# Optimization experiments

Measured on AMD Instinct MI355X. Metric: run time of the kernel, lower is better.

The kernel has to match this reference:

```python
"""Hybrid conditioned decoder trunk: 4 interleaved layers (FoX forgetting attention / chunked causal gMLP),
each followed by a causal depthwise-conv gated FFN; adaLN conditioning on every sub-layer; final RMSNorm.

Inputs:  x (BATCH, SEQ, D_MODEL) float32, c (BATCH, D_MODEL) float32, plus parameters.
Output:  (BATCH, SEQ, D_MODEL)
"""
import jax, jax.numpy as jnp
from jax import lax

D_MODEL = 2048
BATCH = 8
SEQ = 4096
DEPTH = 4

N_MIXERS = 2
N_A = (DEPTH + 1) // 2
N_B = DEPTH // 2
HEAD_DIM = 128
N_HEADS = D_MODEL // HEAD_DIM
Q_BLOCK = 128
CHUNK = 128
D_GM = D_MODEL
GM_GROUP = 128
N_GM_GROUPS = D_GM // GM_GROUP
D_FF = 5504
CONV_W = 3
EPS = 1e-6


def rms_norm(x, g):
    xf = x.astype(jnp.float32)
    y = xf * lax.rsqrt(jnp.mean(xf * xf, axis=-1, keepdims=True) + EPS)
    return (y * g.astype(jnp.float32)).astype(x.dtype)


def modulate(h, shift, scale):
    return h * (1 + scale[:, None, :]) + shift[:, None, :]


def fox_attention(h, w_in, b_f, w_o):
    """Forgetting attention: softmax(q k^T / sqrt(d) + F_t - F_s) v, F = cumsum(log sigmoid(forget logits))."""
    B, S, D = h.shape
    proj = h @ w_in
    q = proj[..., :D].reshape(B, S, N_HEADS, HEAD_DIM).transpose(0, 2, 1, 3)
    k = proj[..., D:2 * D].reshape(B, S, N_HEADS, HEAD_DIM).transpose(0, 2, 1, 3)
    v = proj[..., 2 * D:3 * D].reshape(B, S, N_HEADS, HEAD_DIM).transpose(0, 2, 1, 3)
    f_logit = (proj[..., 3 * D:] + b_f).astype(jnp.float32)
    log_f = jax.nn.log_sigmoid(f_logit)
    F = jnp.cumsum(log_f, axis=1).transpose(0, 2, 1)
    scale = HEAD_DIM ** -0.5
    outs = []
    for i in range(S // Q_BLOCK):
        lo, hi = i * Q_BLOCK, (i + 1) * Q_BLOCK
        qb = q[:, :, lo:hi]
        kb = k[:, :, :hi]
        vb = v[:, :, :hi]
        s = jnp.einsum('bhqd,bhkd->bhqk', qb, kb).astype(jnp.float32) * scale
        s = s + F[:, :, lo:hi, None] - F[:, :, None, :hi]
        q_pos = lo + jnp.arange(Q_BLOCK)
        k_pos = jnp.arange(hi)
        mask = k_pos[None, :] <= q_pos[:, None]
        s = jnp.where(mask, s, -jnp.inf)
        p = jax.nn.softmax(s, axis=-1).astype(v.dtype)
        outs.append(jnp.einsum('bhqk,bhkd->bhqd', p, vb))
    o = jnp.concatenate(outs, axis=2)
    o = o.transpose(0, 2, 1, 3).reshape(B, S, D)
    return o @ w_o


def chunked_gmlp(h, w_in, v_g, w_s, b_s, w_o):
    """gMLP spatial gating within 128-position chunks: u * (W_s v + b), W_s causal lower-triangular per group."""
    B, S, _ = h.shape
    z = jax.nn.gelu(h @ w_in)
    u, v = z[..., :D_GM], z[..., D_GM:]
    v = rms_norm(v, v_g)
    vc = v.reshape(B, S // CHUNK, CHUNK, N_GM_GROUPS, GM_GROUP)
    causal = jnp.tril(jnp.ones((CHUNK, CHUNK), dtype=w_s.dtype))
    w = w_s * causal[None]
    sv = jnp.einsum('gts,bnsgd->bntgd', w, vc)
    sv = sv + b_s.T[None, None, :, :, None]
    gated = u * sv.reshape(B, S, D_GM)
    return gated @ w_o


def conv_ffn(h, w_in, conv_w, conv_b, w_out):
    """Gated MLP with causal depthwise conv (width 3) between up-projection and activation."""
    a = h @ w_in
    S = a.shape[1]
    ap = jnp.pad(a, ((0, 0), (CONV_W - 1, 0), (0, 0)))
    a = (conv_w[0] * ap[:, 0:S] + conv_w[1] * ap[:, 1:S + 1]
         + conv_w[2] * ap[:, 2:S + 2] + conv_b)
    gate, up = a[..., :D_FF], a[..., D_FF:]
    return (jax.nn.silu(gate) * up) @ w_out


def setup_inputs(seed: int = 0) -> dict:
    key = jax.random.key(seed)
    ks = jax.random.split(key, 24)
    f32 = jnp.float32
    nrm = lambda k, shape, s: jax.random.normal(k, shape, f32) * s
    D = D_MODEL
    return {
        "x": nrm(ks[0], (BATCH, SEQ, D), 1.0),
        "c": nrm(ks[1], (BATCH, D), 1.0),
        "mod_w": nrm(ks[2], (DEPTH, D, 6 * D), 0.5 * D ** -0.5),
        "mod_b": nrm(ks[3], (DEPTH, 6 * D), 0.02),
        "mix_norm_g": 1.0 + nrm(ks[4], (DEPTH, D), 0.02),
        "ffn_norm_g": 1.0 + nrm(ks[5], (DEPTH, D), 0.02),
        "attn_w_in": nrm(ks[6], (N_A, D, 3 * D + N_HEADS), D ** -0.5),
        "attn_b_f": jax.random.uniform(ks[7], (N_A, N_HEADS), f32, 1.0, 6.0),
        "attn_w_o": nrm(ks[8], (N_A, D, D), D ** -0.5),
        "gm_w_in": nrm(ks[9], (N_B, D, 2 * D_GM), D ** -0.5),
        "gm_v_g": 1.0 + nrm(ks[10], (N_B, D_GM), 0.02),
        "gm_w_s": nrm(ks[11], (N_B, N_GM_GROUPS, CHUNK, CHUNK), CHUNK ** -0.5),
        "gm_b_s": 1.0 + nrm(ks[12], (N_B, N_GM_GROUPS, CHUNK), 0.1),
        "gm_w_o": nrm(ks[13], (N_B, D_GM, D), D_GM ** -0.5),
        "ffn_w_in": nrm(ks[14], (DEPTH, D, 2 * D_FF), D ** -0.5),
        "ffn_conv_w": nrm(ks[15], (DEPTH, CONV_W, 2 * D_FF), CONV_W ** -0.5),
        "ffn_conv_b": nrm(ks[16], (DEPTH, 2 * D_FF), 0.02),
        "ffn_w_out": nrm(ks[17], (DEPTH, D_FF, D), D_FF ** -0.5),
        "final_g": 1.0 + nrm(ks[18], (D,), 0.02),
    }


def reference(x, c, mod_w, mod_b, mix_norm_g, ffn_norm_g, attn_w_in, attn_b_f, attn_w_o,
              gm_w_in, gm_v_g, gm_w_s, gm_b_s, gm_w_o, ffn_w_in, ffn_conv_w, ffn_conv_b,
              ffn_w_out, final_g):
    c_act = jax.nn.silu(c)
    for i in range(DEPTH):
        mod = c_act @ mod_w[i] + mod_b[i]
        sh1, sc1, g1, sh2, sc2, g2 = jnp.split(mod, 6, axis=-1)
        h = modulate(rms_norm(x, mix_norm_g[i]), sh1, sc1)
        j = i // N_MIXERS
        if i % N_MIXERS == 0:
            y = fox_attention(h, attn_w_in[j], attn_b_f[j], attn_w_o[j])
        else:
            y = chunked_gmlp(h, gm_w_in[j], gm_v_g[j], gm_w_s[j], gm_b_s[j], gm_w_o[j])
        x = x + g1[:, None, :] * y
        h = modulate(rms_norm(x, ffn_norm_g[i]), sh2, sc2)
        x = x + g2[:, None, :] * conv_ffn(h, ffn_w_in[i], ffn_conv_w[i], ffn_conv_b[i], ffn_w_out[i])
    return rms_norm(x, final_g)
```

## Files before the change

kernel.hip:

```cpp
#include <hip/hip_runtime.h>
#include <hip/hip_bf16.h>
#include <cstdio>
#include <cstdint>
__device__ __forceinline__ int ltid() { int t = (int)threadIdx.x; asm volatile("" : "+v"(t)); return t; }
namespace pg8 {
#define PG8_LAS __attribute__((address_space(3)))
typedef unsigned short bf16_t;
typedef short bf16x8 __attribute__((ext_vector_type(8)));
typedef float f32x4 __attribute__((ext_vector_type(4)));
typedef unsigned u32x4 __attribute__((ext_vector_type(4)));
constexpr int BM = 256, BK = 64, HALF = 128, HTB = HALF * BK * 2  , STAGE_BYTES = 8 * HTB, NXCD = 8, WGM = 8;

__host__ __device__ __forceinline__ int lds_byte(int r, int c) { const int st = (r >> 4) * 2 + (c >> 5), rr = r & 15, cc = c & 31, ob = rr * 64 + cc * 2; return st * 1024 + (ob ^ (((ob >> 9) & 1) << 5)); }
__host__ __device__ __forceinline__ void stage_rc(int b, int& R, int& C) { const int st = b / 1024, sb = b % 1024, swz = sb ^ (((sb >> 9) & 1) << 5); R = (st >> 1) * 16 + swz / 64; C = (st & 1) * 32 + (swz % 64) / 2; }
__host__ __device__ __forceinline__ int perm32(int rho) { const int n = rho >> 4, i = rho & 15; return 8 * (i >> 2) + 4 * n + (i & 3); }

struct Unit { int pm, pn; };
struct Gemm { const bf16_t* A; const bf16_t* Bt; int M, N, K; };

struct StaticOrder {
    int nM, nN, nwg, G, c;
    __host__ __device__ void init(int M, int N, int G_, int c_) { nM = M / BM; nN = N / BM; nwg = nM * nN; G = G_; c = c_; }
    __host__ __device__ bool next(int i, Unit& u) const {
        const long L = (long)i * G + c; if (L >= nwg) return false;
        int wgid = (int)L; { const int q = nwg / NXCD, r = nwg % NXCD, xcd = wgid % NXCD, off = wgid / NXCD; wgid = (xcd < r ? xcd * (q + 1) : r * (q + 1) + (xcd - r) * q) + off; }
        const int nig = WGM * nN, gid = wgid / nig, fm = gid * WGM, gsz = (nM - fm) < WGM ? (nM - fm) : WGM;
        u.pm = fm + ((wgid % nig) % gsz); u.pn = (wgid % nig) / gsz; return true;
    }
    __device__ __forceinline__ void a_ready(const Unit&) const {}
    __device__ __forceinline__ void done(const Unit&) const {}
};
__device__ __forceinline__ unsigned cvt_pk_bf16(float lo, float hi) { unsigned r; asm volatile("v_cvt_pk_bf16_f32 %0, %1, %2" : "=v"(r) : "v"(lo), "v"(hi)); return r; }
typedef float f32x2 __attribute__((ext_vector_type(2)));
__device__ __forceinline__ f32x2 gelu_pk(f32x2 v) {
    const f32x2 av = __builtin_elementwise_abs(v), d = av * 0.2316418882f + 1.0f;
    f32x2 t; t.x = __builtin_amdgcn_rcpf(d.x); t.y = __builtin_amdgcn_rcpf(d.y);
    f32x2 q = t * 0.5307027145f + (-0.7265760135f); q = q * t + 0.7107068705f; q = q * t + (-0.142248368f); q = q * t + 0.127414796f; q = q * t;
    const f32x2 s = (v * v) * (-0.72134752044f);
    f32x2 e; e.x = __builtin_amdgcn_exp2f(s.x); e.y = __builtin_amdgcn_exp2f(s.y);
    const f32x2 m = v * (q * e), r = v - m;
    f32x2 o; o.x = v.x < 0.f ? m.x : r.x; o.y = v.y < 0.f ? m.y : r.y; return o;
}

struct RowAffine {
// ... 98 lines not shown
#pragma unroll
        for (int k = 0; k < 8; ++k) { const int ai = k >> 2, m = k & 3, row = row0 + ai * HALF + m * 16; const size_t off = (size_t)row * 2048 + col0; float s = 0.f;
            if (k + 2 < 8) ER_LOAD(k + 2);
            __builtin_amdgcn_sched_barrier(0);
#pragma unroll
            for (int bj = 0; bj < 2; ++bj) { const u32x4 xw = xbuf[k % 3][bj];
                const f32x4 x0 = (f32x4){__builtin_bit_cast(float, xw.x << 16), __builtin_bit_cast(float, xw.x & 0xffff0000u), __builtin_bit_cast(float, xw.y << 16), __builtin_bit_cast(float, xw.y & 0xffff0000u)};
                const f32x4 x1 = (f32x4){__builtin_bit_cast(float, xw.z << 16), __builtin_bit_cast(float, xw.z & 0xffff0000u), __builtin_bit_cast(float, xw.w << 16), __builtin_bit_cast(float, xw.w & 0xffff0000u)};
                const f32x4 o0 = x0 + gv[bj][0] * acc[ai][bj][m][0], o1 = x1 + gv[bj][1] * acc[ai][bj][m][1];
                u32x4 w; w.x = cvt_pk_bf16(o0[0], o0[1]); w.y = cvt_pk_bf16(o0[2], o0[3]); w.z = cvt_pk_bf16(o1[0], o1[1]); w.w = cvt_pk_bf16(o1[2], o1[3]);
                *(u32x4*)(xb + off + bj * HALF) = w;
                if (xg) { const f32x4 y0 = o0 * gs[bj][0], y1 = o1 * gs[bj][1]; u32x4 g; g.x = cvt_pk_bf16(y0[0], y0[1]); g.y = cvt_pk_bf16(y0[2], y0[3]); g.z = cvt_pk_bf16(y1[0], y1[1]); g.w = cvt_pk_bf16(y1[2], y1[3]);
                    *(u32x4*)(xg + off + bj * HALF) = g;
                    s += (o0[0] * o0[0] + o0[1] * o0[1]) + (o0[2] * o0[2] + o0[3] * o0[3]) + (o1[0] * o1[0] + o1[1] * o1[1]) + (o1[2] * o1[2] + o1[3] * o1[3]); } }
            ss[k] = s;
            __builtin_amdgcn_sched_barrier(0); }
#undef ER_LOAD
        if (xg) {
#pragma unroll
            for (int k = 0; k < 8; ++k) ss[k] += __shfl_xor(ss[k], 16);
#pragma unroll
            for (int k = 0; k < 8; ++k) ss[k] += __shfl_xor(ss[k], 32);
            if (fq == 0) {
#pragma unroll
                for (int k = 0; k < 8; ++k) __hip_atomic_fetch_add(rss + row0 + (k >> 2) * HALF + (k & 3) * 16, (unsigned long long)(ss[k] * 1048576.0f), __ATOMIC_RELAXED, __HIP_MEMORY_SCOPE_AGENT); } }
    }
};
__device__ __forceinline__ int f2i(float v) { return __builtin_bit_cast(int, v); }
__device__ __forceinline__ float i2f(int v) { return __builtin_bit_cast(float, v); }
template <int SH> __device__ __forceinline__ float dpp_ror(float v) { return i2f(__builtin_amdgcn_update_dpp(0, f2i(v), 0x120 + SH, 0xf, 0xf, true)); }
template <int SH> __device__ __forceinline__ float dpp_shr_fill(float fill, float cur) { return i2f(__builtin_amdgcn_update_dpp(f2i(fill), f2i(cur), 0x110 + SH, 0xf, 0xf, false)); }
struct EpiConv {
    static constexpr bool PERM = true, AFTER_DRAIN = false;
    bf16_t* ACT; const float* cw; const float* cb; float* HALO; PG8_LAS float* X; RowAffine ra;
    __device__ __forceinline__ void stage(const Unit& u, int p, int wid, int lane) const { ra.stage<true>(u, p, wid, lane); }
    __device__ __forceinline__ void operator()(f32x4 (&acc)[2][2][4][2], const Unit& u, int p, int wr, int wc, int fr, int fq) const {
        const int tcol = wc * 32 + 8 * fq, ch0 = u.pn * 128 + tcol;
        ra.apply(acc, p, wr, wc, fr, fq);
#if defined(MK_KREP) && MK_KREP > 1
#pragma unroll
        for (int ai = 0; ai < 2; ++ai)
#pragma unroll
            for (int bj = 0; bj < 2; ++bj)
#pragma unroll
                for (int m = 0; m < 4; ++m)
#pragma unroll
                    for (int n = 0; n < 2; ++n) acc[ai][bj][m][n] *= (1.0f / MK_KREP);
#endif
        if (fr >= 14) {
#pragma unroll
            for (int ai = 0; ai < 2; ++ai)
#pragma unroll
                for (int bj = 0; bj < 2; ++bj)
#pragma unroll
                    for (int n = 0; n < 2; ++n) *(PG8_LAS f32x4*)(X + (((ai * 2 + wr) * 2 + (fr - 14)) * 256) + bj * 128 + tcol + 4 * n) = acc[ai][bj][3][n];
            if (wr == 1) {
#pragma unroll
                for (int bj = 0; bj < 2; ++bj)
#pragma unroll
                    for (int n = 0; n < 2; ++n) *(f32x4*)(HALO + ((size_t)u.pm * 4 + 2 + (fr - 14)) * 11008 + bj * 5504 + ch0 + 4 * n) = acc[1][bj][3][n]; }
        }
        if (fr < 2 && wr == 0) {
#pragma unroll
            for (int bj = 0; bj < 2; ++bj)
#pragma unroll
                for (int n = 0; n < 2; ++n) *(f32x4*)(HALO + ((size_t)u.pm * 4 + fr) * 11008 + bj * 5504 + ch0 + 4 * n) = acc[0][bj][0][n]; }
        asm volatile("s_waitcnt lgkmcnt(0)" ::: "memory"); __builtin_amdgcn_s_barrier(); asm volatile("" ::: "memory");
#pragma unroll
        for (int bj = 0; bj < 2; ++bj) {
            f32x4 w0[2], w1[2], w2[2], bb[2];
#pragma unroll
            for (int n = 0; n < 2; ++n) { const float* p = cw + bj * 5504 + ch0 + 4 * n; w0[n] = *(const f32x4*)p; w1[n] = *(const f32x4*)(p + 11008); w2[n] = *(const f32x4*)(p + 2 * 11008); bb[n] = *(const f32x4*)(cb + bj * 5504 + ch0 + 4 * n); }
            __builtin_amdgcn_sched_barrier(0);
#pragma unroll
            for (int ai = 0; ai < 2; ++ai) { const int g = ai * 2 + wr;
#pragma unroll
                for (int n = 0; n < 2; ++n) {
                    f32x4 h1 = (f32x4){0.f, 0.f, 0.f, 0.f}, h2 = h1;
                    if (g > 0) { h1 = *(const PG8_LAS f32x4*)(X + (((g - 1) * 2 + 1) * 256) + bj * 128 + tcol + 4 * n); h2 = *(const PG8_LAS f32x4*)(X + (((g - 1) * 2 + (fr & 1)) * 256) + bj * 128 + tcol + 4 * n); }
#pragma unroll
                    for (int m = 3; m >= 0; --m) { const f32x4 x = acc[ai][bj][m][n]; f32x4 r;
#pragma unroll
                        for (int e = 0; e < 4; ++e) { float f1, f2;
                            if (m > 0) { const float xp = acc[ai][bj][m - 1][n][e]; f1 = dpp_ror<1>(xp); f2 = dpp_ror<2>(xp); } else { f1 = h1[e]; f2 = h2[e]; }
                            const float p1 = dpp_shr_fill<1>(f1, x[e]), p2 = dpp_shr_fill<2>(f2, x[e]);
                            r[e] = bb[n][e] + w2[n][e] * x[e] + w1[n][e] * p1 + w0[n][e] * p2; }
                        asm volatile("" : "+v"(r));
                        acc[ai][bj][m][n] = r; }
                    __builtin_amdgcn_sched_barrier(0); } }
        }
        const int row0 = u.pm * BM + wr * 64 + fr;
#pragma unroll
        for (int ai = 0; ai < 2; ++ai)
#pragma unroll
            for (int m = 0; m < 4; ++m) { f32x4 o[2];
#pragma unroll
                for (int n = 0; n < 2; ++n)
#pragma unroll
                    for (int e = 0; e < 4; ++e) { const float gt = acc[ai][0][m][n][e]; o[n][e] = gt * __builtin_amdgcn_rcpf(1.0f + __builtin_amdgcn_exp2f(gt * -1.4426950408889634f)) * acc[ai][1][m][n][e]; }
                u32x4 w; w.x = cvt_pk_bf16(o[0][0], o[0][1]); w.y = cvt_pk_bf16(o[0][2], o[0][3]); w.z = cvt_pk_bf16(o[1][0], o[1][1]); w.w = cvt_pk_bf16(o[1][2], o[1][3]);
                *(u32x4*)(ACT + (size_t)(row0 + ai * HALF + m * 16) * 5504 + ch0) = w; }
    }
};
template <class Epi, class Sched, bool ALIGN_EPI = false, bool SP2 = false, int KREP = 1>
__device__ __forceinline__ void gemm_phase(PG8_LAS unsigned char* lds, const Gemm g, const Sched& S, const Epi& E) {
    const int tid = ltid(), wid = __builtin_amdgcn_readfirstlane(tid >> 6), lane = tid & 63, wr = wid >> 2, wc = wid & 3, fr = lane & 15, fq = lane >> 4;
    const int K = g.K, nt = K / BK;
    unsigned voffA[2], voffB[2];
#pragma unroll
    for (int i = 0; i < 2; ++i) { int R, C; stage_rc(tid * 16 + i * 8192, R, C); const int Rb = Epi::PERM ? ((R & ~31) + perm32(R & 31)) : R;
        voffA[i] = (unsigned)(R * K + C) * 2u; voffB[i] = (unsigned)(Rb * K + C) * 2u; }
    const size_t kstep = (size_t)(BK * 2);
    const size_t hstep = (size_t)HALF * K * 2;
    const size_t tstep = 2 * hstep;
    const unsigned ldsw = (unsigned)wid * 1024u;
    const int aoff = lds_byte(wr * 64 + fr, fq * 8), boff = lds_byte(wc * 32 + fr, fq * 8);
#define PG8_SA(b, h) (((b) * 2 + (h)) * HTB)
#define PG8_SB(b, h) ((4 + (b) * 2 + (h)) * HTB)
#define PG8_STAGE(bufoff, gbase, voff) do { _Pragma("unroll") for (int _i = 0; _i < 2; ++_i) \
        __builtin_amdgcn_global_load_lds((const unsigned*)((const char*)(gbase) + (voff)[_i]), (PG8_LAS unsigned*)(lds + (bufoff) + ldsw + _i * 8192), 16, 0, 0); } while (0)
#define PG8_LDA(dst, b, h) do { _Pragma("unroll") for (int m = 0; m < 4; ++m) _Pragma("unroll") for (int k = 0; k < 2; ++k) dst[m][k] = *(const PG8_LAS bf16x8*)(lds + PG8_SA(b, h) + aoff + m * 2048 + k * 1024); } while (0)
#define PG8_LDB(dst, b, h) do { _Pragma("unroll") for (int n = 0; n < 2; ++n) _Pragma("unroll") for (int k = 0; k < 2; ++k) dst[n][k] = *(const PG8_LAS bf16x8*)(lds + PG8_SB(b, h) + boff + n * 2048 + k * 1024); } while (0)
#define PG8_MMA(ai, bj, At, Bt) do { __builtin_amdgcn_s_setprio(1); _Pragma("unroll") for (int m = 0; m < 4; ++m) _Pragma("unroll") for (int n = 0; n < 2; ++n) _Pragma("unroll") for (int k = 0; k < 2; ++k) \
        acc[ai][bj][m][n] = __builtin_amdgcn_mfma_f32_16x16x32_bf16(Bt[n][k], At[m][k], acc[ai][bj][m][n], 0, 0, 0); __builtin_amdgcn_s_setprio(0); } while (0)
#define PG8_WAIT_V(n) asm volatile("s_waitcnt vmcnt(" #n ")" ::: "memory")
#define PG8_WAIT_L(n) asm volatile("s_waitcnt lgkmcnt(" #n ")" ::: "memory")
#define PG8_BAR __builtin_amdgcn_s_barrier()
#define PG8_SCHED __builtin_amdgcn_sched_barrier(0)
    Unit cur, nxt; int ui = 0;
    if (!S.next(0, cur)) return;
    E.stage(cur, 0, wid, lane);
    f32x4 acc[2][2][4][2];
#pragma unroll
    for (int a = 0; a < 2; ++a)
// ... 298 lines not shown
#pragma unroll
    for (int r = 0; r < 16; ++r) rli[r] = __builtin_amdgcn_rcpf(li_l[crow(r, hi)]);
    TOut* Ow = cur.O + (size_t)(wid * QBLK) * OPITCH;
#pragma unroll
    for (int r = 0; r < 16; ++r) { const int orow = crow(r, hi);
#pragma unroll
        for (int d0 = 0; d0 < 4; ++d0) { const float v = o[d0][r] * rli[r];
            if constexpr (same_t<TOut, float>::v) { Ow[(size_t)orow * OPITCH + d0 * 32 + r32] = v; }
            else { const float vn = __shfl_xor(v, 1);
                   if ((r32 & 1) == 0) *(unsigned*)(Ow + (size_t)orow * OPITCH + d0 * 32 + r32) = cvtpk(v, vn); } } }
    if constexpr (F32) {
#pragma unroll
        for (int d0 = 0; d0 < 8; ++d0) S.qr[d0] = pack8(S.tq[2 * d0], S.tq[2 * d0 + 1]); }
    __syncthreads();
#undef RESC
#undef KBASE
#undef ACT
#undef MASKT
#undef SEAM_K0
#undef HALF_STEP
}
#undef ROW
#undef VMW
#undef VMWN
#undef SLOAD_H
#undef SWRITE_HK
#undef SWRITE_HV
#undef SWRITE_H
#undef SLOAD_F
#undef SWRITE_KF
#undef SWRITE_VF
constexpr int NQB = SQ / QB, NXI = NQB / 2, NITEMS = NXI * B * H;
struct SwaItem { int bh, qb0, qb1; };
__device__ __forceinline__ SwaItem swa_decode(int L) { SwaItem it; it.bh = L / NXI; const int x = L - it.bh * NXI; it.qb0 = x; it.qb1 = NQB - 1 - x; return it; }
template <class TIn, class TOut>
__device__ __forceinline__ BlockRef<TIn, TOut> swa_ref(const SwaItem& it, int pass, const TIn* Q, const TIn* K, const TIn* V, TOut* O, const float* FB) {
    const int qb = pass ? it.qb1 : it.qb0;
    BlockRef<TIn, TOut> r;
    r.Q = Q + ((size_t)it.bh * SQ + (size_t)qb * QB) * D;
    r.O = O + ((size_t)(it.bh / H) * SQ + (size_t)qb * QB) * OPITCH + (it.bh % H) * D;
    r.K = K + (size_t)it.bh * SKV * D; r.V = V + (size_t)it.bh * SKV * D; r.FB = FB + (size_t)it.bh * SKV; r.P0 = qb * QB;
    return r;
}
__device__ __forceinline__ void att_phase(char* lds, const bf16* Q, const bf16* K, const bf16* V, bf16* O, const float* FB, int wg, int nwg) {
    int L = wg; if (L >= NITEMS) return;
    SwaItem it = swa_decode(L); int pass = 0;
    BlockRef<bf16, bf16> cur = swa_ref<bf16, bf16>(it, 0, Q, K, V, O, FB);
    Seam<bf16> S;
    causal_swa_prime<bf16, bf16>(cur, WINDOW, lds, S);
    for (;;) {
        const bool more_pass = pass == 0 && it.qb1 != it.qb0, more_item = L + nwg < NITEMS, last = !more_pass && !more_item;
        SwaItem itn = it; int passn = pass + 1, Ln = L;
        if (!more_pass) { passn = 0; Ln = more_item ? L + nwg : L; itn = swa_decode(Ln); }
        const BlockRef<bf16, bf16> nxt = last ? cur : swa_ref<bf16, bf16>(itn, passn, Q, K, V, O, FB);
        causal_swa_block<bf16, bf16>(cur, nxt, SKV, WINDOW, lds, S);
        if (last) break;
        cur = nxt; it = itn; pass = passn; L = Ln;
    }
}
}
constexpr int DM = 2048, NBATCH = 8, SEQ = 4096, DEPTH = 4, NHEAD = 16, HDIM = 128, DFF = 5504, NFF2 = 2 * DFF, MTOK = NBATCH * SEQ;
constexpr int NQKVF = 3 * DM + NHEAD;
constexpr float EPS = 1e-6f;
constexpr int NWAVES = 8;
#ifndef MK_PER_PHASE
#define MK_PER_PHASE 0
#endif
constexpr size_t MiB = 1u << 20;
constexpr size_t WS_CTL = 0, CTL_ZERO_BYTES = 3 * MiB + 512 * 1024;
constexpr size_t WS_RSS = 1 * MiB;
constexpr size_t WS_VSS = 3 * MiB;
constexpr size_t WS_MOD = 3 * MiB + 512 * 1024;
constexpr size_t WS_SHT = 5 * MiB;
constexpr size_t WS_BIASV = 5 * MiB + 512 * 1024;
constexpr size_t WS_LOGF = 7 * MiB + 512 * 1024;
constexpr size_t WS_FB = 9 * MiB + 512 * 1024;
constexpr size_t WS_WQKV = 12 * MiB;
constexpr size_t WQKV_STRIDE = 25 * MiB / 2;
constexpr size_t WS_WO = 62 * MiB;
constexpr size_t WS_WGI = 78 * MiB;
constexpr size_t WS_WGO = 110 * MiB;
constexpr size_t WS_WF1 = 126 * MiB;
constexpr size_t WS_WF2 = 298 * MiB;
constexpr size_t WS_H = 384 * MiB;
constexpr size_t WS_H2 = 512 * MiB;
constexpr size_t WS_XB = 640 * MiB;
constexpr size_t WS_R = 768 * MiB;
constexpr size_t WS_END = WS_R + 384 * MiB;
constexpr int BV_QKVF = 0, BV_GI = 2 * 8 * NQKVF, BV_F1 = BV_GI + 2 * 8 * 4096;
constexpr int CW_TMO = 0, CW_BAR = 4096;

constexpr int RING_OFF = 0, RING_BYTES = 131072, XCH_OFF = 131072;
constexpr int LDSCTL_OFF = 146432, MISC_OFF = LDSCTL_OFF + 320;
constexpr int LDS_BYTES = 147456;

#define GAS __attribute__((address_space(1)))
#define LAS __attribute__((address_space(3)))
typedef unsigned short bf16;
typedef unsigned v4u __attribute__((ext_vector_type(4)));
typedef unsigned v2u __attribute__((ext_vector_type(2)));
typedef float f32x4 __attribute__((ext_vector_type(4)));
typedef short bf16x8 __attribute__((ext_vector_type(8)));
typedef GAS unsigned gu32;
typedef unsigned long long u64;
constexpr float FIXS = 1048576.0f, FIXI = 1.0f / (1048576.0f * 2048.0f);
__device__ __forceinline__ float rstd_of(u64 v) { return __builtin_amdgcn_rsqf((float)v * FIXI + 1e-6f); }
#define RLX_AGENT __ATOMIC_RELAXED, __HIP_MEMORY_SCOPE_AGENT
#define LDS_WAIT() asm volatile("s_waitcnt lgkmcnt(0)" ::: "memory")
#define VM_WAIT() asm volatile("s_waitcnt vmcnt(0)" ::: "memory")
__device__ __forceinline__ unsigned f2bf(float f) { unsigned u = __builtin_bit_cast(unsigned, f); return (u + 0x7fffu + ((u >> 16) & 1u)) >> 16; }
__device__ __forceinline__ unsigned pk2(float lo, float hi) { return f2bf(lo) | (f2bf(hi) << 16); }
__device__ __forceinline__ float bf2f(unsigned short b) { return __builtin_bit_cast(float, (unsigned)b << 16); }
__device__ __forceinline__ float bflo(unsigned w) { return __builtin_bit_cast(float, w << 16); }
__device__ __forceinline__ float bfhi(unsigned w) { return __builtin_bit_cast(float, w & 0xffff0000u); }
#define XB_TMO      128
#define XB_XCNT(j)  (256  + 64 * (j))
#define XB_XSUB(j)  (1280 + 64 * (j))
#define XB_XGEN(j)  (2304 + 64 * (j))
#define XB_TOP      3328
#define XB_TOPGEN   3392
#define XCD_BAR_WORDS 3456
#define XB_SPIN_CAP (1u << 18)

__device__ __forceinline__ unsigned xb_ld(unsigned* p)              { return __hip_atomic_load((GAS unsigned*)p, __ATOMIC_RELAXED, __HIP_MEMORY_SCOPE_AGENT); }
__device__ __forceinline__ unsigned xb_add(unsigned* p, unsigned v) { return __hip_atomic_fetch_add((GAS unsigned*)p, v, __ATOMIC_RELAXED, __HIP_MEMORY_SCOPE_AGENT); }
__device__ __forceinline__ unsigned xb_xcc_id() { return (unsigned)__builtin_amdgcn_s_getreg((3 << 11) | 20) & 0xFu; }
#define XB_SPIN(cond, bar) do { unsigned _sp = 0; while (cond) { __builtin_amdgcn_s_sleep(1); \
// ... 288 lines not shown
#pragma unroll
            for (int hf = 0; hf < 2; ++hf) { const unsigned a0 = fox::cvtpk(v[8 * hf + 0], v[8 * hf + 1]), a1 = fox::cvtpk(v[8 * hf + 2], v[8 * hf + 3]), b0 = fox::cvtpk(v[8 * hf + 4], v[8 * hf + 5]), b1 = fox::cvtpk(v[8 * hf + 6], v[8 * hf + 7]);
                auto r0 = __builtin_amdgcn_permlane32_swap(a0, b0, false, false); auto r1 = __builtin_amdgcn_permlane32_swap(a1, b1, false, false);
                v4u w; w.x = r0[0]; w.y = r1[0]; w.z = r0[1]; w.w = r1[1];
                op[d0 * 4 + hf * 2] = w; } } }
        __syncthreads();
    }
}
__device__ __forceinline__ float silu1(float v) { return v * __builtin_amdgcn_rcpf(1.0f + __builtin_amdgcn_exp2f(v * -1.4426950408889634f)); }
__device__ __forceinline__ void fix_phase(Frame& F, const float* HALO, const float* cw, const float* cb, bf16* ACT) {
    constexpr int C4 = DFF / 4;
    for (int item = F.bid * (NWAVES * 64) + F.tid; item < (MTOK / 256) * C4; item += F.G * NWAVES * 64) {
        const int pm = item / C4, c4 = (item % C4) * 4; if ((pm & 15) == 0) continue;
        f32x4 r0[2], r1[2];
#pragma unroll
        for (int part = 0; part < 2; ++part) { const int col = part * DFF + c4;
            const f32x4 am2 = *(const GAS f32x4*)(HALO + ((size_t)(pm - 1) * 4 + 2) * NFF2 + col), am1 = *(const GAS f32x4*)(HALO + ((size_t)(pm - 1) * 4 + 3) * NFF2 + col);
            const f32x4 a0 = *(const GAS f32x4*)(HALO + ((size_t)pm * 4 + 0) * NFF2 + col), a1 = *(const GAS f32x4*)(HALO + ((size_t)pm * 4 + 1) * NFF2 + col);
            const f32x4 w0 = *(const GAS f32x4*)(cw + col), w1 = *(const GAS f32x4*)(cw + NFF2 + col), w2 = *(const GAS f32x4*)(cw + 2 * NFF2 + col), b = *(const GAS f32x4*)(cb + col);
            r0[part] = b + w0 * am2 + w1 * am1 + w2 * a0; r1[part] = b + w0 * am1 + w1 * a0 + w2 * a1; }
        v2u o0, o1;
        o0.x = pk2(silu1(r0[0].x) * r0[1].x, silu1(r0[0].y) * r0[1].y); o0.y = pk2(silu1(r0[0].z) * r0[1].z, silu1(r0[0].w) * r0[1].w);
        o1.x = pk2(silu1(r1[0].x) * r1[1].x, silu1(r1[0].y) * r1[1].y); o1.y = pk2(silu1(r1[0].z) * r1[1].z, silu1(r1[0].w) * r1[1].w);
        *(GAS v2u*)(ACT + ((size_t)pm * 256) * DFF + c4) = o0; *(GAS v2u*)(ACT + ((size_t)pm * 256 + 1) * DFF + c4) = o1;
    }
}
constexpr int NPHASE = 2 + 2 * 7 + 2 * 6 + 1;
struct Args { const float* in[19]; float* out; unsigned char* ws; int ph_lo, ph_hi; };
static_assert(sizeof(Args) == 19 * 8 + 8 + 8 + 8, "Args has no padding bytes");
#ifndef MK_EN
#define MK_EN 0xffffffffu
#endif
#define EN(k) (((MK_EN) >> (k)) & 1u)
#ifndef MK_KREP
#define MK_KREP 1
#endif
#ifndef MK_REP
#define MK_REP 0u
#endif
#define REPN(k) ((((MK_REP) >> (k)) & 1u) ? 2 : 1)
#define W_MOD   ((float*)((unsigned char*)F.wsg + WS_MOD))
#define W_H     ((bf16*)((unsigned char*)F.wsg + WS_H))
#define W_Q     ((bf16*)((unsigned char*)F.wsg + WS_R))
#define W_K     ((bf16*)((unsigned char*)F.wsg + WS_R + 128 * MiB))
#define W_V     ((bf16*)((unsigned char*)F.wsg + WS_R + 256 * MiB))
#define W_Z     ((bf16*)((unsigned char*)F.wsg + WS_R))
#define W_ACT   ((bf16*)((unsigned char*)F.wsg + WS_R))
#define W_HALO  ((float*)((unsigned char*)F.wsg + WS_R + 344 * MiB))
#define W_LOGF  ((float*)((unsigned char*)F.wsg + WS_LOGF))
#define W_FB    ((float*)((unsigned char*)F.wsg + WS_FB))
#define W_VSS(n) ((u64*)((unsigned char*)F.wsg + WS_VSS) + (size_t)(n) * MTOK)
#define W_XB    ((bf16*)((unsigned char*)F.wsg + WS_XB))
#define W_H2    ((bf16*)((unsigned char*)F.wsg + WS_H2))
#define W_RSS(n) ((u64*)((unsigned char*)F.wsg + WS_RSS) + (size_t)(n) * MTOK)
#define W_BIASV ((float*)((unsigned char*)F.wsg + WS_BIASV))
#define W_MODI  (W_MOD + (size_t)i * 8 * 12288)
#define XOUT_(k) W_XB
#define XG_(k, p) (p)
__global__ void __launch_bounds__(NWAVES * 64, 2) mega_fwd(Args args) {
    extern __shared__ __attribute__((aligned(16))) unsigned char lds[];
    Frame F;
    F.lds = (LAS unsigned char*)lds; F.ldsg = (char*)lds;
    F.MISC = (volatile LAS unsigned*)(F.lds + MISC_OFF);
    for (int u = threadIdx.x; u < (LDS_BYTES - LDSCTL_OFF) / 4; u += NWAVES * 64) ((LAS unsigned*)(F.lds + LDSCTL_OFF))[u] = 0u;
    __syncthreads();
    if (threadIdx.x == 0) {
        const int G = gridDim.x, bx = blockIdx.x; const unsigned long long kp = (unsigned long long)__builtin_amdgcn_kernarg_segment_ptr(), wp = (unsigned long long)args.ws, op = (unsigned long long)args.out;
        F.MISC[MW_BID] = (unsigned)bx; F.MISC[MW_G] = (unsigned)G; F.MISC[MW_VCU] = (unsigned)((G % 8 == 0) ? (bx % 8) * (G / 8) + bx / 8 : bx);
        F.MISC[MW_INP] = (unsigned)kp; F.MISC[MW_INP_HI] = (unsigned)(kp >> 32); F.MISC[MW_WS] = (unsigned)wp; F.MISC[MW_WS_HI] = (unsigned)(wp >> 32); F.MISC[MW_OUT] = (unsigned)op; F.MISC[MW_OUT_HI] = (unsigned)(op >> 32);
    }
    __syncthreads();
    XcdBarrier bar; bar.bar = (unsigned*)(args.ws + WS_CTL) + CW_BAR; bar.x = 0; bar.st = nullptr;
    if (!MK_PER_PHASE) bar = xcd_barrier_post((unsigned*)(args.ws + WS_CTL) + CW_BAR, F.MISC + 8);
    const int lo = args.ph_lo, hi = args.ph_hi;
    int ph = 0;
#define RUN() (lo <= ph && ph < hi && relaunder(F))
#define SEAM() do { if (!MK_PER_PHASE) { if (lo <= ph && ph + 1 < hi) { relaunder(F); bar.bar = (unsigned*)((unsigned char*)F.wsg + WS_CTL) + CW_BAR; asm volatile("" : "+s"(bar.x)); xcd_barrier(bar); } } ++ph; } while (0)

    if (EN(0) && RUN()) for (int rep_ = 0; rep_ < REPN(0); ++rep_) pro_a_phase(F);
    SEAM();
    if (EN(1) && RUN()) for (int rep_ = 0; rep_ < REPN(1); ++rep_) { pro_b_phase(F); xg0_phase(F, F.in(IN_X), F.in(IN_MIXG), W_MOD + DM, W_H, W_XB, W_RSS(0)); }
    SEAM();
    for (int i = 0; i < DEPTH; ++i) {
        const int j = i >> 1;
        if ((i & 1) == 0) {
            if (EN(3) && RUN()) for (int rep_ = 0; rep_ < REPN(3); ++rep_) {
                const bf16* wq = (const bf16*)((unsigned char*)F.wsg + WS_WQKV) + (size_t)j * WQKV_STRIDE; const float* bvq = W_BIASV + BV_QKVF + (size_t)j * 8 * NQKVF;
                fg_phase(F, W_H, wq + (size_t)6144 * DM, F.in(IN_ABF) + j * 16, W_RSS(2 * i), bvq + 6144, W_LOGF);
                pg8::Gemm g{W_H, wq, MTOK, 6144, DM}; pg8::StaticOrder S; S.init(MTOK, 6144, F.G, F.bid);
                pg8::EpiQKV E{W_Q, (size_t)(64 * MiB), fox::QSCALE, pg8::RowAffine{W_RSS(2 * i), bvq, NQKVF, (LAS float*)(F.lds + XCH_OFF + 8192)}};
                pg8::gemm_phase<pg8::EpiQKV, pg8::StaticOrder, true, true>(F.lds + RING_OFF, g, S, E);
            }
            SEAM();
            if (EN(4) && RUN()) for (int rep_ = 0; rep_ < REPN(4); ++rep_) cum_phase(F, W_LOGF, W_FB);
            SEAM();
            if (EN(5) && RUN()) for (int rep_ = 0; rep_ < REPN(5); ++rep_) fox::att_phase(F.ldsg + RING_OFF, (const fox::bf16*)W_Q, (const fox::bf16*)W_K, (const fox::bf16*)W_V, (fox::bf16*)W_H, W_FB, F.bid, F.G);
            SEAM();
            if (EN(6) && RUN()) for (int rep_ = 0; rep_ < REPN(6); ++rep_) {
                pg8::Gemm g{W_H, (const bf16*)((unsigned char*)F.wsg + WS_WO) + (size_t)j * DM * DM, MTOK, DM, DM}; pg8::StaticOrder S; S.init(MTOK, DM, F.G, F.bid);
                pg8::EpiRes E{XOUT_(6), W_MODI + 2 * DM, 12288, XG_(6, W_H2), F.in(IN_FFNG) + i * DM, W_MODI + 4 * DM, W_RSS(2 * i + 1), (LAS float*)(F.lds + XCH_OFF)};
                pg8::gemm_phase<pg8::EpiRes, pg8::StaticOrder, true, true>(F.lds + RING_OFF, g, S, E);
            }
            SEAM();
        } else {
            if (EN(7) && RUN()) for (int rep_ = 0; rep_ < REPN(7); ++rep_) {
                pg8::Gemm g{W_H, (const bf16*)((unsigned char*)F.wsg + WS_WGI) + (size_t)j * 4096 * DM, MTOK, 4096, DM}; pg8::StaticOrder S; S.init(MTOK, 4096, F.G, F.bid);
                pg8::EpiStore<1> E{W_Z, 4096, pg8::RowAffine{W_RSS(2 * i), W_BIASV + BV_GI + (size_t)j * 8 * 4096, 4096, (LAS float*)(F.lds + XCH_OFF + 8192)}, W_VSS(j)};
                pg8::gemm_phase<pg8::EpiStore<1>, pg8::StaticOrder, true, true>(F.lds + RING_OFF, g, S, E);
            }
            SEAM();
            if (EN(9) && RUN()) for (int rep_ = 0; rep_ < REPN(9); ++rep_) gate_phase(F, W_Z, W_VSS(j), F.in(IN_GVG) + j * DM, F.in(IN_GWS) + (size_t)j * 16 * 128 * 128, F.in(IN_GBS) + j * 16 * 128, W_H);
            SEAM();
            if (EN(10) && RUN()) for (int rep_ = 0; rep_ < REPN(10); ++rep_) {
                pg8::Gemm g{W_H, (const bf16*)((unsigned char*)F.wsg + WS_WGO) + (size_t)j * DM * DM, MTOK, DM, DM}; pg8::StaticOrder S; S.init(MTOK, DM, F.G, F.bid);
                pg8::EpiRes E{XOUT_(10), W_MODI + 2 * DM, 12288, XG_(10, W_H2), F.in(IN_FFNG) + i * DM, W_MODI + 4 * DM, W_RSS(2 * i + 1), (LAS float*)(F.lds + XCH_OFF)};
                pg8::gemm_phase<pg8::EpiRes, pg8::StaticOrder, true, true>(F.lds + RING_OFF, g, S, E);
            }
            SEAM();
        }
        if (EN(11) && RUN()) for (int rep_ = 0; rep_ < REPN(11); ++rep_) {
            pg8::Gemm g{W_H2, (const bf16*)((unsigned char*)F.wsg + WS_WF1) + (size_t)i * NFF2 * DM, MTOK, NFF2, DM}; pg8::StaticOrder S; S.init(MTOK, NFF2, F.G, F.bid);
            pg8::EpiConv E{W_ACT, F.in(IN_FCW) + (size_t)i * 3 * NFF2, F.in(IN_FCB) + (size_t)i * NFF2, W_HALO, (LAS float*)(F.lds + XCH_OFF), pg8::RowAffine{W_RSS(2 * i + 1), W_BIASV + BV_F1 + (size_t)i * 8 * NFF2, NFF2, (LAS float*)(F.lds + XCH_OFF + 8192)}};
            pg8::gemm_phase<pg8::EpiConv, pg8::StaticOrder, true, true, MK_KREP>(F.lds + RING_OFF, g, S, E);
        }
        SEAM();
        if (EN(12) && RUN()) for (int rep_ = 0; rep_ < REPN(12); ++rep_) fix_phase(F, W_HALO, F.in(IN_FCW) + (size_t)i * 3 * NFF2, F.in(IN_FCB) + (size_t)i * NFF2, W_ACT);
        SEAM();
        if (EN(13) && RUN()) for (int rep_ = 0; rep_ < REPN(13); ++rep_) {
            pg8::Gemm g{W_ACT, (const bf16*)((unsigned char*)F.wsg + WS_WF2) + (size_t)i * DM * DFF, MTOK, DM, DFF}; pg8::StaticOrder S; S.init(MTOK, DM, F.G, F.bid);
            const int in_ = i < DEPTH - 1 ? i + 1 : i;
            pg8::EpiRes E{XOUT_(13), W_MODI + 5 * DM, 12288, XG_(13, i < DEPTH - 1 ? W_H : (bf16*)nullptr), F.in(IN_MIXG) + in_ * DM, W_MOD + (size_t)in_ * 8 * 12288 + DM, W_RSS(2 * in_), (LAS float*)(F.lds + XCH_OFF)};
            pg8::gemm_phase<pg8::EpiRes, pg8::StaticOrder, true, true>(F.lds + RING_OFF, g, S, E);
        }
        SEAM();
    }
    if (EN(14) && RUN()) normf_phase(F, W_XB, F.in(IN_FING), (float*)F.outg);
#undef RUN
#undef SEAM
}

extern "C" void kernel_launch(void* const* d_in, const int* in_sizes, int n_in, void* d_out, int out_size, void* d_ws, size_t ws_size, hipStream_t stream) {
    static int grid = 0;
    if (grid == 0) {
        if (n_in != 19 || out_size != MTOK * DM || ws_size < WS_END) { fprintf(stderr, "kernel_launch: unexpected shapes (n_in %d, out %d, ws %zu < %zu)\n", n_in, out_size, ws_size, (size_t)WS_END); grid = -1; return; }
        int dev = 0, cus = 0, per_cu = 0;
        if (hipGetDevice(&dev) != hipSuccess || hipDeviceGetAttribute(&cus, hipDeviceAttributeMultiprocessorCount, dev) != hipSuccess) { grid = -1; return; }
        if (hipFuncSetAttribute((const void*)mega_fwd, hipFuncAttributeMaxDynamicSharedMemorySize, LDS_BYTES) != hipSuccess) { fprintf(stderr, "kernel_launch: hipFuncSetAttribute failed\n"); grid = -1; return; }
        if (hipOccupancyMaxActiveBlocksPerMultiprocessor(&per_cu, (const void*)mega_fwd, NWAVES * 64, LDS_BYTES) != hipSuccess || per_cu < 1) { fprintf(stderr, "kernel_launch: occupancy query says %d\n", per_cu); }
        (void)hipGetLastError();
        grid = cus;
    }
    if (grid < 0) return;
    if (hipMemsetAsync((char*)d_ws + WS_CTL, 0, CTL_ZERO_BYTES, stream) != hipSuccess) return;
    Args a{};
    for (int i = 0; i < 19; ++i) a.in[i] = (const float*)d_in[i];
    a.out = (float*)d_out; a.ws = (unsigned char*)d_ws;
#if MK_PER_PHASE
    for (int p = 0; p < NPHASE; ++p) { a.ph_lo = p; a.ph_hi = p + 1; hipLaunchKernelGGL(mega_fwd, dim3(grid), dim3(NWAVES * 64), LDS_BYTES, stream, a); }
#else
    a.ph_lo = 0; a.ph_hi = NPHASE; hipLaunchKernelGGL(mega_fwd, dim3(grid), dim3(NWAVES * 64), LDS_BYTES, stream, a);
#endif
}
```

Measured before the change: 13.28 ms.

## Stage conv weights in LDS, regroup GEMM tile swizzle, remap attention items to XCDs

Conv epilogue weights and bias are now prefetched into a new LDS region with global_load_lds during the stage step, replacing per-thread global loads inside the epilogue. The epilogue loop is reordered to finish each row half before storing it. The GEMM group width WGM drops from 8 to 4, and attention work items are remapped so each XCD gets a contiguous set of batch-head pairs for L2 locality. LDS usage grows, and new tuning macros are added whose defaults keep existing behaviour.

```diff
diff --git a/kernel.hip b/kernel.hip
--- a/kernel.hip
+++ b/kernel.hip
@@ -9,7 +9,11 @@
 typedef short bf16x8 __attribute__((ext_vector_type(8)));
 typedef float f32x4 __attribute__((ext_vector_type(4)));
 typedef unsigned u32x4 __attribute__((ext_vector_type(4)));
-constexpr int BM = 256, BK = 64, HALF = 128, HTB = HALF * BK * 2  , STAGE_BYTES = 8 * HTB, NXCD = 8, WGM = 8;
+constexpr int BM = 256, BK = 64, HALF = 128, HTB = HALF * BK * 2  , STAGE_BYTES = 8 * HTB, NXCD = 8;
+#ifndef MK_WGM
+#define MK_WGM 4
+#endif
+constexpr int WGM = MK_WGM;
 
 __host__ __device__ __forceinline__ int lds_byte(int r, int c) { const int st = (r >> 4) * 2 + (c >> 5), rr = r & 15, cc = c & 31, ob = rr * 64 + cc * 2; return st * 1024 + (ob ^ (((ob >> 9) & 1) << 5)); }
 __host__ __device__ __forceinline__ void stage_rc(int b, int& R, int& C) { const int st = b / 1024, sb = b % 1024, swz = sb ^ (((sb >> 9) & 1) << 5); R = (st >> 1) * 16 + swz / 64; C = (st & 1) * 32 + (swz % 64) / 2; }
@@ -174,8 +178,10 @@
 template <int SH> __device__ __forceinline__ float dpp_shr_fill(float fill, float cur) { return i2f(__builtin_amdgcn_update_dpp(f2i(fill), f2i(cur), 0x110 + SH, 0xf, 0xf, false)); }
 struct EpiConv {
     static constexpr bool PERM = true, AFTER_DRAIN = false;
-    bf16_t* ACT; const float* cw; const float* cb; float* HALO; PG8_LAS float* X; RowAffine ra;
-    __device__ __forceinline__ void stage(const Unit& u, int p, int wid, int lane) const { ra.stage<true>(u, p, wid, lane); }
+    bf16_t* ACT; const float* cw; const float* cb; float* HALO; PG8_LAS float* X; RowAffine ra; PG8_LAS float* TW;
+    __device__ __forceinline__ void stage(const Unit& u, int p, int wid, int lane) const { ra.stage<true>(u, p, wid, lane);
+        if (wid >= 3 && wid <= 6) { const int k = wid - 3, col = (lane < 32) ? (u.pn * 128 + lane * 4) : (5504 + u.pn * 128 + (lane - 32) * 4);
+            __builtin_amdgcn_global_load_lds((const unsigned*)((k < 3 ? cw + (size_t)k * 11008 : cb) + col), (PG8_LAS unsigned*)(TW + p * 1024 + k * 256), 16, 0, 0); } }
     __device__ __forceinline__ void operator()(f32x4 (&acc)[2][2][4][2], const Unit& u, int p, int wr, int wc, int fr, int fq) const {
         const int tcol = wc * 32 + 8 * fq, ch0 = u.pn * 128 + tcol;
         ra.apply(acc, p, wr, wc, fr, fq);
@@ -208,16 +214,15 @@
 #pragma unroll
                 for (int n = 0; n < 2; ++n) *(f32x4*)(HALO + ((size_t)u.pm * 4 + fr) * 11008 + bj * 5504 + ch0 + 4 * n) = acc[0][bj][0][n]; }
         asm volatile("s_waitcnt lgkmcnt(0)" ::: "memory"); __builtin_amdgcn_s_barrier(); asm volatile("" ::: "memory");
-#pragma unroll
-        for (int bj = 0; bj < 2; ++bj) {
-            f32x4 w0[2], w1[2], w2[2], bb[2];
-#pragma unroll
-            for (int n = 0; n < 2; ++n) { const float* p = cw + bj * 5504 + ch0 + 4 * n; w0[n] = *(const f32x4*)p; w1[n] = *(const f32x4*)(p + 11008); w2[n] = *(const f32x4*)(p + 2 * 11008); bb[n] = *(const f32x4*)(cb + bj * 5504 + ch0 + 4 * n); }
-            __builtin_amdgcn_sched_barrier(0);
-#pragma unroll
-            for (int ai = 0; ai < 2; ++ai) { const int g = ai * 2 + wr;
+        const PG8_LAS float* Tw = TW + p * 1024 + tcol;
+        const int row0 = u.pm * BM + wr * 64 + fr;
+#pragma unroll
+        for (int ai = 0; ai < 2; ++ai) { const int g = ai * 2 + wr;
+#pragma unroll
+            for (int bj = 0; bj < 2; ++bj)
 #pragma unroll
                 for (int n = 0; n < 2; ++n) {
+                    const f32x4 w0 = *(const PG8_LAS f32x4*)(Tw + bj * 128 + 4 * n), w1 = *(const PG8_LAS f32x4*)(Tw + 256 + bj * 128 + 4 * n), w2 = *(const PG8_LAS f32x4*)(Tw + 512 + bj * 128 + 4 * n), bb = *(const PG8_LAS f32x4*)(Tw + 768 + bj * 128 + 4 * n);
                     f32x4 h1 = (f32x4){0.f, 0.f, 0.f, 0.f}, h2 = h1;
                     if (g > 0) { h1 = *(const PG8_LAS f32x4*)(X + (((g - 1) * 2 + 1) * 256) + bj * 128 + tcol + 4 * n); h2 = *(const PG8_LAS f32x4*)(X + (((g - 1) * 2 + (fr & 1)) * 256) + bj * 128 + tcol + 4 * n); }
 #pragma unroll
@@ -226,14 +231,10 @@
                         for (int e = 0; e < 4; ++e) { float f1, f2;
                             if (m > 0) { const float xp = acc[ai][bj][m - 1][n][e]; f1 = dpp_ror<1>(xp); f2 = dpp_ror<2>(xp); } else { f1 = h1[e]; f2 = h2[e]; }
                             const float p1 = dpp_shr_fill<1>(f1, x[e]), p2 = dpp_shr_fill<2>(f2, x[e]);
-                            r[e] = bb[n][e] + w2[n][e] * x[e] + w1[n][e] * p1 + w0[n][e] * p2; }
+                            r[e] = bb[e] + w2[e] * x[e] + w1[e] * p1 + w0[e] * p2; }
                         asm volatile("" : "+v"(r));
                         acc[ai][bj][m][n] = r; }
-                    __builtin_amdgcn_sched_barrier(0); } }
-        }
-        const int row0 = u.pm * BM + wr * 64 + fr;
-#pragma unroll
-        for (int ai = 0; ai < 2; ++ai)
+                    __builtin_amdgcn_sched_barrier(0); }
 #pragma unroll
             for (int m = 0; m < 4; ++m) { f32x4 o[2];
 #pragma unroll
@@ -242,6 +243,7 @@
                     for (int e = 0; e < 4; ++e) { const float gt = acc[ai][0][m][n][e]; o[n][e] = gt * __builtin_amdgcn_rcpf(1.0f + __builtin_amdgcn_exp2f(gt * -1.4426950408889634f)) * acc[ai][1][m][n][e]; }
                 u32x4 w; w.x = cvt_pk_bf16(o[0][0], o[0][1]); w.y = cvt_pk_bf16(o[0][2], o[0][3]); w.z = cvt_pk_bf16(o[1][0], o[1][1]); w.w = cvt_pk_bf16(o[1][2], o[1][3]);
                 *(u32x4*)(ACT + (size_t)(row0 + ai * HALF + m * 16) * 5504 + ch0) = w; }
+            __builtin_amdgcn_sched_barrier(0); }
     }
 };
 template <class Epi, class Sched, bool ALIGN_EPI = false, bool SP2 = false, int KREP = 1>
@@ -606,7 +608,7 @@
 #undef SWRITE_VF
 constexpr int NQB = SQ / QB, NXI = NQB / 2, NITEMS = NXI * B * H;
 struct SwaItem { int bh, qb0, qb1; };
-__device__ __forceinline__ SwaItem swa_decode(int L) { SwaItem it; it.bh = L / NXI; const int x = L - it.bh * NXI; it.qb0 = x; it.qb1 = NQB - 1 - x; return it; }
+__device__ __forceinline__ SwaItem swa_decode(int L) { SwaItem it; const int xcd = L & 7, k = L >> 3; it.bh = (k / NXI) * 8 + xcd; const int x = k % NXI; it.qb0 = x; it.qb1 = NQB - 1 - x; return it; }
 template <class TIn, class TOut>
 __device__ __forceinline__ BlockRef<TIn, TOut> swa_ref(const SwaItem& it, int pass, const TIn* Q, const TIn* K, const TIn* V, TOut* O, const float* FB) {
     const int qb = pass ? it.qb1 : it.qb0;
@@ -665,8 +667,9 @@
 constexpr int CW_TMO = 0, CW_BAR = 4096;
 
 constexpr int RING_OFF = 0, RING_BYTES = 131072, XCH_OFF = 131072;
-constexpr int LDSCTL_OFF = 146432, MISC_OFF = LDSCTL_OFF + 320;
-constexpr int LDS_BYTES = 147456;
+constexpr int CWT_OFF = 131072 + 14336;
+constexpr int LDSCTL_OFF = 155648, MISC_OFF = LDSCTL_OFF + 320;
+constexpr int LDS_BYTES = 159744;
 
 #define GAS __attribute__((address_space(1)))
 #define LAS __attribute__((address_space(3)))
@@ -1021,6 +1024,12 @@
 #define MK_EN 0xffffffffu
 #endif
 #define EN(k) (((MK_EN) >> (k)) & 1u)
+#ifndef MK_SP2
+#define MK_SP2 true
+#endif
+#ifndef MK_BAR2
+#define MK_BAR2 0
+#endif
 #ifndef MK_KREP
 #define MK_KREP 1
 #endif
@@ -1064,7 +1073,7 @@
     const int lo = args.ph_lo, hi = args.ph_hi;
     int ph = 0;
 #define RUN() (lo <= ph && ph < hi && relaunder(F))
-#define SEAM() do { if (!MK_PER_PHASE) { if (lo <= ph && ph + 1 < hi) { relaunder(F); bar.bar = (unsigned*)((unsigned char*)F.wsg + WS_CTL) + CW_BAR; asm volatile("" : "+s"(bar.x)); xcd_barrier(bar); } } ++ph; } while (0)
+#define SEAM() do { if (!MK_PER_PHASE) { if (lo <= ph && ph + 1 < hi) { relaunder(F); bar.bar = (unsigned*)((unsigned char*)F.wsg + WS_CTL) + CW_BAR; asm volatile("" : "+s"(bar.x)); xcd_barrier(bar); if (MK_BAR2) xcd_barrier(bar); } } ++ph; } while (0)
 
     if (EN(0) && RUN()) for (int rep_ = 0; rep_ < REPN(0); ++rep_) pro_a_phase(F);
     SEAM();
@@ -1078,7 +1087,7 @@
                 fg_phase(F, W_H, wq + (size_t)6144 * DM, F.in(IN_ABF) + j * 16, W_RSS(2 * i), bvq + 6144, W_LOGF);
                 pg8::Gemm g{W_H, wq, MTOK, 6144, DM}; pg8::StaticOrder S; S.init(MTOK, 6144, F.G, F.bid);
                 pg8::EpiQKV E{W_Q, (size_t)(64 * MiB), fox::QSCALE, pg8::RowAffine{W_RSS(2 * i), bvq, NQKVF, (LAS float*)(F.lds + XCH_OFF + 8192)}};
-                pg8::gemm_phase<pg8::EpiQKV, pg8::StaticOrder, true, true>(F.lds + RING_OFF, g, S, E);
+                pg8::gemm_phase<pg8::EpiQKV, pg8::StaticOrder, true, MK_SP2>(F.lds + RING_OFF, g, S, E);
             }
             SEAM();
             if (EN(4) && RUN()) for (int rep_ = 0; rep_ < REPN(4); ++rep_) cum_phase(F, W_LOGF, W_FB);
@@ -1088,14 +1097,14 @@
             if (EN(6) && RUN()) for (int rep_ = 0; rep_ < REPN(6); ++rep_) {
                 pg8::Gemm g{W_H, (const bf16*)((unsigned char*)F.wsg + WS_WO) + (size_t)j * DM * DM, MTOK, DM, DM}; pg8::StaticOrder S; S.init(MTOK, DM, F.G, F.bid);
                 pg8::EpiRes E{XOUT_(6), W_MODI + 2 * DM, 12288, XG_(6, W_H2), F.in(IN_FFNG) + i * DM, W_MODI + 4 * DM, W_RSS(2 * i + 1), (LAS float*)(F.lds + XCH_OFF)};
-                pg8::gemm_phase<pg8::EpiRes, pg8::StaticOrder, true, true>(F.lds + RING_OFF, g, S, E);
+                pg8::gemm_phase<pg8::EpiRes, pg8::StaticOrder, true, MK_SP2>(F.lds + RING_OFF, g, S, E);
             }
             SEAM();
         } else {
             if (EN(7) && RUN()) for (int rep_ = 0; rep_ < REPN(7); ++rep_) {
                 pg8::Gemm g{W_H, (const bf16*)((unsigned char*)F.wsg + WS_WGI) + (size_t)j * 4096 * DM, MTOK, 4096, DM}; pg8::StaticOrder S; S.init(MTOK, 4096, F.G, F.bid);
                 pg8::EpiStore<1> E{W_Z, 4096, pg8::RowAffine{W_RSS(2 * i), W_BIASV + BV_GI + (size_t)j * 8 * 4096, 4096, (LAS float*)(F.lds + XCH_OFF + 8192)}, W_VSS(j)};
-                pg8::gemm_phase<pg8::EpiStore<1>, pg8::StaticOrder, true, true>(F.lds + RING_OFF, g, S, E);
+                pg8::gemm_phase<pg8::EpiStore<1>, pg8::StaticOrder, true, MK_SP2>(F.lds + RING_OFF, g, S, E);
             }
             SEAM();
             if (EN(9) && RUN()) for (int rep_ = 0; rep_ < REPN(9); ++rep_) gate_phase(F, W_Z, W_VSS(j), F.in(IN_GVG) + j * DM, F.in(IN_GWS) + (size_t)j * 16 * 128 * 128, F.in(IN_GBS) + j * 16 * 128, W_H);
@@ -1103,14 +1112,14 @@
             if (EN(10) && RUN()) for (int rep_ = 0; rep_ < REPN(10); ++rep_) {
                 pg8::Gemm g{W_H, (const bf16*)((unsigned char*)F.wsg + WS_WGO) + (size_t)j * DM * DM, MTOK, DM, DM}; pg8::StaticOrder S; S.init(MTOK, DM, F.G, F.bid);
                 pg8::EpiRes E{XOUT_(10), W_MODI + 2 * DM, 12288, XG_(10, W_H2), F.in(IN_FFNG) + i * DM, W_MODI + 4 * DM, W_RSS(2 * i + 1), (LAS float*)(F.lds + XCH_OFF)};
-                pg8::gemm_phase<pg8::EpiRes, pg8::StaticOrder, true, true>(F.lds + RING_OFF, g, S, E);
+                pg8::gemm_phase<pg8::EpiRes, pg8::StaticOrder, true, MK_SP2>(F.lds + RING_OFF, g, S, E);
             }
             SEAM();
         }
         if (EN(11) && RUN()) for (int rep_ = 0; rep_ < REPN(11); ++rep_) {
             pg8::Gemm g{W_H2, (const bf16*)((unsigned char*)F.wsg + WS_WF1) + (size_t)i * NFF2 * DM, MTOK, NFF2, DM}; pg8::StaticOrder S; S.init(MTOK, NFF2, F.G, F.bid);
-            pg8::EpiConv E{W_ACT, F.in(IN_FCW) + (size_t)i * 3 * NFF2, F.in(IN_FCB) + (size_t)i * NFF2, W_HALO, (LAS float*)(F.lds + XCH_OFF), pg8::RowAffine{W_RSS(2 * i + 1), W_BIASV + BV_F1 + (size_t)i * 8 * NFF2, NFF2, (LAS float*)(F.lds + XCH_OFF + 8192)}};
-            pg8::gemm_phase<pg8::EpiConv, pg8::StaticOrder, true, true, MK_KREP>(F.lds + RING_OFF, g, S, E);
+            pg8::EpiConv E{W_ACT, F.in(IN_FCW) + (size_t)i * 3 * NFF2, F.in(IN_FCB) + (size_t)i * NFF2, W_HALO, (LAS float*)(F.lds + XCH_OFF), pg8::RowAffine{W_RSS(2 * i + 1), W_BIASV + BV_F1 + (size_t)i * 8 * NFF2, NFF2, (LAS float*)(F.lds + XCH_OFF + 8192)}, (LAS float*)(F.lds + CWT_OFF)};
+            pg8::gemm_phase<pg8::EpiConv, pg8::StaticOrder, true, MK_SP2, MK_KREP>(F.lds + RING_OFF, g, S, E);
         }
         SEAM();
         if (EN(12) && RUN()) for (int rep_ = 0; rep_ < REPN(12); ++rep_) fix_phase(F, W_HALO, F.in(IN_FCW) + (size_t)i * 3 * NFF2, F.in(IN_FCB) + (size_t)i * NFF2, W_ACT);
@@ -1119,7 +1128,7 @@
             pg8::Gemm g{W_ACT, (const bf16*)((unsigned char*)F.wsg + WS_WF2) + (size_t)i * DM * DFF, MTOK, DM, DFF}; pg8::StaticOrder S; S.init(MTOK, DM, F.G, F.bid);
             const int in_ = i < DEPTH - 1 ? i + 1 : i;
             pg8::EpiRes E{XOUT_(13), W_MODI + 5 * DM, 12288, XG_(13, i < DEPTH - 1 ? W_H : (bf16*)nullptr), F.in(IN_MIXG) + in_ * DM, W_MOD + (size_t)in_ * 8 * 12288 + DM, W_RSS(2 * in_), (LAS float*)(F.lds + XCH_OFF)};
-            pg8::gemm_phase<pg8::EpiRes, pg8::StaticOrder, true, true>(F.lds + RING_OFF, g, S, E);
+            pg8::gemm_phase<pg8::EpiRes, pg8::StaticOrder, true, MK_SP2>(F.lds + RING_OFF, g, S, E);
         }
         SEAM();
     }
```

Result: no change. 13.06 ms (-1.6%).
